# Performance work log

Hardware: AMD Instinct MI355X
Metric: run time of the kernel (lower is better)

Reference implementation:

```python
"""One layer of a hybrid decoder trunk: parallel sliding-window GQA with sinks and HGRN2 branches merged by per-channel sigmoid gates, sandwich RMSNorm, SwiGLU FFN and per-layer input embeddings.

Inputs:  x (BATCH, SEQ, D_MODEL) f32, p (DEPTH, BATCH, SEQ, 256) f32, positions (BATCH, SEQ) int32, plus per-layer parameters stacked on a leading DEPTH axis.
Output:  (BATCH, SEQ, D_MODEL)
"""
import jax, jax.numpy as jnp
from jax import lax
import numpy as np

D_MODEL = 2048
BATCH = 2
SEQ = 8192
DEPTH = 1

PLE_DIM = 256

ATTN_HEADS = 16
ATTN_KV_HEADS = 4
ATTN_HEAD_DIM = 64
ATTN_GROUP = ATTN_HEADS // ATTN_KV_HEADS
ATTN_Q_WIDTH = ATTN_HEADS * ATTN_HEAD_DIM
ATTN_KV_WIDTH = ATTN_KV_HEADS * ATTN_HEAD_DIM
WINDOW = 128
ATTN_BLOCK = 128
ROPE_THETA = 10000.0

HGRN_WIDTH = D_MODEL // 2
HGRN_EXPAND = 128
HGRN_HEADS = HGRN_WIDTH // HGRN_EXPAND
HGRN_DK = HGRN_EXPAND
HGRN_DV = HGRN_WIDTH // HGRN_HEADS
HGRN_CHUNK = 64

D_FF = ((8 * D_MODEL + 3 * 256 - 1) // (3 * 256)) * 256

RMS_EPS = 1e-6

IN_SIZES = (ATTN_Q_WIDTH, ATTN_KV_WIDTH, ATTN_KV_WIDTH,
            HGRN_HEADS * HGRN_DK, HGRN_HEADS * HGRN_DK, HGRN_HEADS * HGRN_DV, HGRN_HEADS * HGRN_DV,
            D_MODEL, D_MODEL)
IN_WIDTH = sum(IN_SIZES)


def rms_norm(x, gain):
    xf = x.astype(jnp.float32)
    y = xf * lax.rsqrt(jnp.mean(xf * xf, axis=-1, keepdims=True) + RMS_EPS)
    return (y * gain.astype(jnp.float32)).astype(x.dtype)


def rotary(t, positions):
    half = t.shape[-1] // 2
    inv_freq = ROPE_THETA ** (-jnp.arange(half, dtype=jnp.float32) / half)
    ang = positions.astype(jnp.float32)[..., None] * inv_freq
    cos = jnp.cos(ang)[:, :, None, :]
    sin = jnp.sin(ang)[:, :, None, :]
    t1 = t[..., :half].astype(jnp.float32)
    t2 = t[..., half:].astype(jnp.float32)
    return jnp.concatenate([t1 * cos - t2 * sin, t2 * cos + t1 * sin], axis=-1).astype(t.dtype)


def sliding_window_attention(q, k, v, sinks):
    B, S, _, D = q.shape
    nb = S // ATTN_BLOCK
    qb = q.reshape(B, nb, ATTN_BLOCK, ATTN_KV_HEADS, ATTN_GROUP, D)

    def band(t):
        tp = jnp.pad(t, ((0, 0), (ATTN_BLOCK, 0), (0, 0), (0, 0)))
        tb = tp.reshape(B, nb + 1, ATTN_BLOCK, ATTN_KV_HEADS, D)
        return jnp.concatenate([tb[:, :-1], tb[:, 1:]], axis=2)

    kb, vb = band(k), band(v)
    scores = jnp.einsum('bnqhgd,bnkhd->bnhgqk', qb, kb,
                        preferred_element_type=jnp.float32) * (D ** -0.5)
    qi = jnp.arange(ATTN_BLOCK)[:, None] + ATTN_BLOCK
    ki = jnp.arange(2 * ATTN_BLOCK)[None, :]
    local = (ki <= qi) & (qi - ki < WINDOW)
    not_pad = (jnp.arange(nb) > 0)[:, None, None] | (ki >= ATTN_BLOCK)[None]
    valid = local[None] & not_pad
    scores = jnp.where(valid[None, :, None, None], scores, -jnp.inf)
    sink = jnp.broadcast_to(
        sinks.astype(jnp.float32).reshape(1, 1, ATTN_KV_HEADS, ATTN_GROUP, 1, 1),
        scores.shape[:-1] + (1,))
    probs = jax.nn.softmax(jnp.concatenate([scores, sink], axis=-1), axis=-1)[..., :-1]
    out = jnp.einsum('bnhgqk,bnkhd->bnqhgd', probs.astype(v.dtype), vb)
    return out.reshape(B, S, ATTN_HEADS * D)


def hgrn2_recurrence(q, f_logit, i, lb):
    B, S = q.shape[0], q.shape[1]
    nc = S // HGRN_CHUNK
    lb = lb.astype(jnp.float32)
    z = f_logit.astype(jnp.float32)
    log_f = jnp.log(lb + (1.0 - lb) * jax.nn.sigmoid(z))
    k = (1.0 - lb) * jax.nn.sigmoid(-z)
    qf = jax.nn.silu(q.astype(jnp.float32)) * (HGRN_DK ** -0.5)
    vf = i.astype(jnp.float32)

    def to_chunks(t):
        return t.reshape(B, nc, HGRN_CHUNK, HGRN_HEADS, t.shape[-1]).transpose(1, 0, 3, 2, 4)

    qc, kc, vc = to_chunks(qf), to_chunks(k), to_chunks(vf)
    bc = jnp.cumsum(to_chunks(log_f), axis=3)
    causal = jnp.tril(jnp.ones((HGRN_CHUNK, HGRN_CHUNK), dtype=bool))

    def step(state, inp):
        q_c, k_c, v_c, b_c = inp
        b_last = b_c[:, :, -1:, :]
        o_inter = jnp.einsum('bhtk,bhkv->bhtv', q_c * jnp.exp(b_c), state)
        diff = b_c[:, :, :, None, :] - b_c[:, :, None, :, :]
        decay = jnp.exp(jnp.where(causal[:, :, None], diff, -jnp.inf))
        scores = jnp.einsum('bhtk,bhsk,bhtsk->bhts', q_c, k_c, decay)
        o_intra = jnp.einsum('bhts,bhsv->bhtv', scores, v_c)
        new_state = (jnp.exp(b_last[:, :, 0, :])[..., None] * state
                     + jnp.einsum('bhsk,bhsv->bhkv', k_c * jnp.exp(b_last - b_c), v_c))
        return new_state, o_inter + o_intra

    state0 = jnp.zeros((B, HGRN_HEADS, HGRN_DK, HGRN_DV), jnp.float32)
    _, o = lax.scan(step, state0, (qc, kc, vc, bc))
    return o.transpose(1, 0, 3, 2, 4).reshape(B, S, HGRN_HEADS, HGRN_DV).astype(q.dtype)


def setup_inputs(seed: int = 0) -> dict:
    key = jax.random.key(seed)
    ks = jax.random.split(key, 20)

    def dense(k, fan_in, fan_out):
        return jax.random.normal(k, (DEPTH, fan_in, fan_out), jnp.float32) * fan_in ** -0.5

    def gain(k, n):
        return 1.0 + 0.02 * jax.random.normal(k, (DEPTH, n), jnp.float32)

    return {
        "x": jax.random.normal(ks[0], (BATCH, SEQ, D_MODEL), jnp.float32),
        "p": jax.random.normal(ks[1], (DEPTH, BATCH, SEQ, PLE_DIM), jnp.float32),
        "positions": jnp.broadcast_to(jnp.arange(SEQ, dtype=jnp.int32), (BATCH, SEQ)),
        "g_mix_pre": gain(ks[2], D_MODEL),
        "w_in": dense(ks[3], D_MODEL, IN_WIDTH),
        "attn_sinks": jax.random.normal(ks[4], (DEPTH, ATTN_HEADS), jnp.float32),
        "hgrn_lb_logits": 0.5 * jax.random.normal(ks[5], (DEPTH + 1, HGRN_HEADS * HGRN_DK), jnp.float32),
        "hgrn_gnorm": gain(ks[6], HGRN_DV),
        "w_attn_branch": dense(ks[7], ATTN_Q_WIDTH, D_MODEL),
        "w_hgrn_branch": dense(ks[8], HGRN_HEADS * HGRN_DV, D_MODEL),
        "w_out": dense(ks[9], D_MODEL, D_MODEL),
        "g_mix_post": gain(ks[10], D_MODEL),
        "g_ffn_pre": gain(ks[11], D_MODEL),
        "w_gate_up": dense(ks[12], D_MODEL, 2 * D_FF),
        "w_down": dense(ks[13], D_FF, D_MODEL),
        "g_ffn_post": gain(ks[14], D_MODEL),
        "g_ple_pre": gain(ks[15], D_MODEL),
        "w_ple_gate": dense(ks[16], D_MODEL, D_MODEL),
        "w_ple_proj": dense(ks[17], PLE_DIM, D_MODEL),
        "g_ple_post": gain(ks[18], D_MODEL),
    }


def reference(x, p, positions, g_mix_pre, w_in, attn_sinks, hgrn_lb_logits, hgrn_gnorm,
              w_attn_branch, w_hgrn_branch, w_out, g_mix_post, g_ffn_pre, w_gate_up, w_down,
              g_ffn_post, g_ple_pre, w_ple_gate, w_ple_proj, g_ple_post):
    B, S, _ = x.shape
    split_at = np.cumsum(IN_SIZES)[:-1].tolist()
    lb_all = jnp.cumsum(jax.nn.softmax(hgrn_lb_logits.astype(jnp.float32), axis=0), axis=0)
    for layer in range(DEPTH):
        h = rms_norm(x, g_mix_pre[layer])
        proj = h @ w_in[layer]
        aq, ak, av, hq, hf, hi, hg, gate_a, gate_b = jnp.split(proj, split_at, axis=-1)

        aq = rotary(aq.reshape(B, S, ATTN_HEADS, ATTN_HEAD_DIM), positions)
        ak = rotary(ak.reshape(B, S, ATTN_KV_HEADS, ATTN_HEAD_DIM), positions)
        av = av.reshape(B, S, ATTN_KV_HEADS, ATTN_HEAD_DIM)
        y_attn = sliding_window_attention(aq, ak, av, attn_sinks[layer])

        o = hgrn2_recurrence(hq.reshape(B, S, HGRN_HEADS, HGRN_DK),
                             hf.reshape(B, S, HGRN_HEADS, HGRN_DK),
                             hi.reshape(B, S, HGRN_HEADS, HGRN_DV),
                             lb_all[layer].reshape(HGRN_HEADS, HGRN_DK))
        o = rms_norm(o, hgrn_gnorm[layer]) * jax.nn.silu(hg.reshape(B, S, HGRN_HEADS, HGRN_DV))
        y_hgrn = o.reshape(B, S, HGRN_HEADS * HGRN_DV)

        merged = (jax.nn.sigmoid(gate_a) * (y_attn @ w_attn_branch[layer])
                  + jax.nn.sigmoid(gate_b) * (y_hgrn @ w_hgrn_branch[layer]))
        x = x + rms_norm(merged @ w_out[layer], g_mix_post[layer])

        h = rms_norm(x, g_ffn_pre[layer])
        gate, up = jnp.split(h @ w_gate_up[layer], 2, axis=-1)
        x = x + rms_norm((jax.nn.silu(gate) * up) @ w_down[layer], g_ffn_post[layer])

        ple_gate = jax.nn.sigmoid(rms_norm(x, g_ple_pre[layer]) @ w_ple_gate[layer])
        e = (p[layer].astype(x.dtype) @ w_ple_proj[layer]) * ple_gate
        x = x + rms_norm(e, g_ple_post[layer])
    return x
```

## Files before the change

kernel.hip:

```cpp
#include <hip/hip_runtime.h>
#include <hip/hip_cooperative_groups.h>
#include <cstdio>
#include <cstdint>
namespace cg = cooperative_groups;

#define LAS __attribute__((address_space(3)))
typedef unsigned short bf16_t;
typedef short bf16x8 __attribute__((ext_vector_type(8)));
typedef short bf16x4 __attribute__((ext_vector_type(4)));
typedef float f32x4 __attribute__((ext_vector_type(4)));
typedef float f32x2 __attribute__((ext_vector_type(2)));
typedef unsigned u32x4 __attribute__((ext_vector_type(4)));
typedef unsigned u32x2 __attribute__((ext_vector_type(2)));

constexpr int T = 16384, SEQ = 8192, DM = 2048, INW = 9728, DFF = 5632, NGU = 11264;
constexpr float RMS_EPS = 1e-6f;
constexpr size_t MiB = 1u << 20;
constexpr size_t WS_LB = 65536;
constexpr size_t WS_WMRG = 1 * MiB, WS_WOUT = 9 * MiB, WS_WGU = 17 * MiB, WS_WDN = 61 * MiB, WS_WPG = 83 * MiB, WS_WPP = 91 * MiB;
constexpr size_t WS_HB = 92 * MiB;
constexpr size_t WS_PB = 156 * MiB;
constexpr size_t WS_ROPE = 164 * MiB;
constexpr size_t WS_DC = 164 * MiB;
constexpr size_t WS_PART = 166 * MiB;
constexpr size_t WS_BIG = 168 * MiB;
constexpr size_t WS_WIN = WS_BIG, WS_Q = 206 * MiB, WS_K = 238 * MiB, WS_VT = 246 * MiB, WS_HQ = 254 * MiB, WS_HZ = 286 * MiB, WS_HVT = 318 * MiB,
                 WS_HG = 350 * MiB, WS_GSA = 382 * MiB, WS_GSB = 446 * MiB, WS_END = 510 * MiB;
constexpr size_t WS_ST = WS_BIG;
constexpr size_t WS_MRG = WS_HQ;
constexpr size_t WS_ACT = 334 * MiB;
constexpr size_t WS_Y1 = WS_BIG;
constexpr size_t WS_Y2 = WS_BIG;
constexpr size_t WS_E0 = 334 * MiB;
constexpr size_t WS_E = WS_BIG;
constexpr size_t WS_X2 = 398 * MiB;
constexpr int LDS_BYTES = 159744;
constexpr int LDS_CTL = LDS_BYTES - 1024;

typedef float f32x2_t_ __attribute__((ext_vector_type(2)));
typedef __bf16 bf16x2_t_ __attribute__((ext_vector_type(2)));
__device__ __forceinline__ unsigned cvtpk_(float lo, float hi) { const f32x2_t_ v = {lo, hi}; const bf16x2_t_ b = __builtin_convertvector(v, bf16x2_t_); return __builtin_bit_cast(unsigned, b); }
__device__ __forceinline__ unsigned f2bf(float f) { return cvtpk_(f, f) & 0xffffu; }
__device__ __forceinline__ float bf2f(unsigned h) { return __builtin_bit_cast(float, h << 16); }
__device__ __forceinline__ unsigned pk2(float lo, float hi) { return cvtpk_(lo, hi); }
__device__ __forceinline__ unsigned f2bf_sw(float f) { unsigned u = __builtin_bit_cast(unsigned, f); return (u + 0x7fffu + ((u >> 16) & 1u)) >> 16; }
__device__ __forceinline__ unsigned pk2_sw(float lo, float hi) { return f2bf_sw(lo) | (f2bf_sw(hi) << 16); }
__device__ __forceinline__ float bflo(unsigned w) { return __builtin_bit_cast(float, w << 16); }
__device__ __forceinline__ float bfhi(unsigned w) { return __builtin_bit_cast(float, w & 0xffff0000u); }
__device__ __forceinline__ float wave_sum(float v) {
#pragma unroll
    for (int o = 1; o < 64; o <<= 1) v += __shfl_xor(v, o);
    return v;
}
__device__ __forceinline__ float sigmoidf_(float x) { return __builtin_amdgcn_rcpf(1.0f + __expf(-x)); }
__device__ __forceinline__ f32x4 mfma16(bf16x8 a, bf16x8 b, f32x4 c) { return __builtin_amdgcn_mfma_f32_16x16x32_bf16(a, b, c, 0, 0, 0); }

namespace pg8 {
constexpr int BM = 256, BK = 64, HALF = 128, HTB = HALF * BK * 2, NXCD = 8, WGM = 8;
__host__ __device__ __forceinline__ int lds_byte(int r, int c) { const int st = (r >> 4) * 2 + (c >> 5), rr = r & 15, cc = c & 31, ob = rr * 64 + cc * 2; return st * 1024 + (ob ^ (((ob >> 9) & 1) << 5)); }
__host__ __device__ __forceinline__ void stage_rc(int b, int& R, int& C) { const int st = b / 1024, sb = b % 1024, swz = sb ^ (((sb >> 9) & 1) << 5); R = (st >> 1) * 16 + swz / 64; C = (st & 1) * 32 + (swz % 64) / 2; }
__host__ __device__ __forceinline__ int perm32(int rho) { const int n = rho >> 4, i = rho & 15; return 8 * (i >> 2) + 4 * n + (i & 3); }

struct Unit { int pm, pn, koff, half; };
struct Gemm { const bf16_t* A; const bf16_t* Bt; int ld; int nt; };

struct StaticOrder {
    int nM, nN, nwg, G, c;
    __device__ void init(int M, int N, int G_, int c_) { nM = M / BM; nN = N / BM; nwg = nM * nN; G = G_; c = c_; }
    __device__ bool next(int i, Unit& u) const {
        const long L = (long)i * G + c; if (L >= nwg) return false;
        int wgid = (int)L; { const int q = nwg / NXCD, r = nwg % NXCD, xcd = wgid % NXCD, off = wgid / NXCD; wgid = (xcd < r ? xcd * (q + 1) : r * (q + 1) + (xcd - r) * q) + off; }
        const int nig = WGM * nN, gid = wgid / nig, fm = gid * WGM, gsz = (nM - fm) < WGM ? (nM - fm) : WGM;
        u.pm = fm + ((wgid % nig) % gsz); u.pn = (wgid % nig) / gsz; u.koff = 0; u.half = 0; return true;
    }
};
struct SplitKOrder {
    StaticOrder b; int kbytes;
    __device__ bool next(int i, Unit& u) const { if (!b.next(i >> 1, u)) return false; u.half = i & 1; u.koff = (i & 1) * kbytes; return true; }
};

__device__ __forceinline__ unsigned cvt_pk_bf16(float lo, float hi) { unsigned r; asm volatile("v_cvt_pk_bf16_f32 %0, %1, %2" : "=v"(r) : "v"(lo), "v"(hi)); return r; }
__device__ __forceinline__ u32x4 pack8(f32x4 a, f32x4 b) { u32x4 w; w.x = cvt_pk_bf16(a[0], a[1]); w.y = cvt_pk_bf16(a[2], a[3]); w.z = cvt_pk_bf16(b[0], b[1]); w.w = cvt_pk_bf16(b[2], b[3]); return w; }

template <class Epi, class Sched>
__device__ __forceinline__ void gemm_phase(LAS unsigned char* lds, const Gemm g, const Sched& S, const Epi& E, int tid_in) {
    int tid_ = tid_in; asm volatile("" : "+v"(tid_));
    const int tid = tid_, wid = __builtin_amdgcn_readfirstlane(tid >> 6), lane = tid & 63, wr = wid >> 2, wc = wid & 3, fr = lane & 15, fq = lane >> 4;
    const int K = g.ld, nt = g.nt;
    unsigned voffA[2], voffB[2];
#pragma unroll
    for (int i = 0; i < 2; ++i) { int R, C; stage_rc(tid * 16 + i * 8192, R, C); const int Rb = (R & ~31) + perm32(R & 31);
        voffA[i] = (unsigned)(R * K + C) * 2u; voffB[i] = (unsigned)(Rb * K + C) * 2u; }
    const size_t kstep = (size_t)(BK * 2);
    const size_t hstep = (size_t)HALF * K * 2;
    const size_t tstep = 2 * hstep;
    const unsigned ldsw = (unsigned)wid * 1024u;
    const int aoff = lds_byte(wr * 64 + fr, fq * 8), boff = lds_byte(wc * 32 + fr, fq * 8);
#define PG8_SA(b, h) (((b) * 2 + (h)) * HTB)
#define PG8_SB(b, h) ((4 + (b) * 2 + (h)) * HTB)
#define PG8_STAGE(bufoff, gbase, voff) do { _Pragma("unroll") for (int _i = 0; _i < 2; ++_i) \
        __builtin_amdgcn_global_load_lds((const unsigned*)((const char*)(gbase) + (voff)[_i]), (LAS unsigned*)(lds + (bufoff) + ldsw + _i * 8192), 16, 0, 0); } while (0)
#define PG8_LDA(dst, b, h) do { _Pragma("unroll") for (int m = 0; m < 4; ++m) _Pragma("unroll") for (int k = 0; k < 2; ++k) dst[m][k] = *(const LAS bf16x8*)(lds + PG8_SA(b, h) + aoff + m * 2048 + k * 1024); } while (0)
#define PG8_LDB(dst, b, h) do { _Pragma("unroll") for (int n = 0; n < 2; ++n) _Pragma("unroll") for (int k = 0; k < 2; ++k) dst[n][k] = *(const LAS bf16x8*)(lds + PG8_SB(b, h) + boff + n * 2048 + k * 1024); } while (0)
#define PG8_MMA(ai, bj, At, Bt) do { __builtin_amdgcn_s_setprio(1); _Pragma("unroll") for (int m = 0; m < 4; ++m) _Pragma("unroll") for (int n = 0; n < 2; ++n) _Pragma("unroll") for (int k = 0; k < 2; ++k) \
        acc[ai][bj][m][n] = __builtin_amdgcn_mfma_f32_16x16x32_bf16(Bt[n][k], At[m][k], acc[ai][bj][m][n], 0, 0, 0); __builtin_amdgcn_s_setprio(0); } while (0)
#define PG8_WAIT_V(n) asm volatile("s_waitcnt vmcnt(" #n ")" ::: "memory")
#define PG8_WAIT_L(n) asm volatile("s_waitcnt lgkmcnt(" #n ")" ::: "memory")
#define PG8_BAR __builtin_amdgcn_s_barrier()
#define PG8_SCHED __builtin_amdgcn_sched_barrier(0)
    Unit cur, nxt; int ui = 0;
    if (!S.next(0, cur)) return;
    f32x4 acc[2][2][4][2];
#pragma unroll
    for (int a = 0; a < 2; ++a)
#pragma unroll
        for (int b = 0; b < 2; ++b)
#pragma unroll
            for (int m = 0; m < 4; ++m)
#pragma unroll
                for (int n = 0; n < 2; ++n) acc[a][b][m][n] = (f32x4){0.f, 0.f, 0.f, 0.f};
    bf16x8 At[4][2], B0[2][2], B1[2][2];
    const char* cA = (const char*)g.A + (size_t)cur.pm * tstep + cur.koff; const char* cB = (const char*)g.Bt + (size_t)cur.pn * tstep + cur.koff;
    PG8_STAGE(PG8_SB(0, 0), cB, voffB); PG8_STAGE(PG8_SB(0, 1), cB + hstep, voffB); PG8_STAGE(PG8_SA(0, 0), cA, voffA); PG8_STAGE(PG8_SA(0, 1), cA + hstep, voffA);
    if (wr == 1) PG8_BAR;
    PG8_WAIT_V(2); PG8_BAR;
    PG8_STAGE(PG8_SB(1, 0), cB + kstep, voffB); PG8_STAGE(PG8_SB(1, 1), cB + hstep + kstep, voffB);
    PG8_WAIT_V(4); PG8_BAR;
    for (;;) {
        const bool has_next = S.next(ui + 1, nxt);
        const char* nA = has_next ? (const char*)g.A + (size_t)nxt.pm * tstep + nxt.koff : cA; const char* nB = has_next ? (const char*)g.Bt + (size_t)nxt.pn * tstep + nxt.koff : cB;
        for (int t = 0; t < nt; t += 2) {
            const bool last = (t == nt - 2);
            const char* a1 = cA + (size_t)(t + 1) * kstep;
            const char* a2 = last ? nA : cA + (size_t)(t + 2) * kstep; const char* b2 = last ? nB : cB + (size_t)(t + 2) * kstep;
            const char* a3 = a2 + kstep; const char* b3 = b2 + kstep;
            PG8_LDB(B0, 0, 0); PG8_LDB(B1, 0, 1); PG8_SCHED; PG8_LDA(At, 0, 0); PG8_STAGE(PG8_SA(1, 0), a1, voffA); PG8_STAGE(PG8_SA(1, 1), a1 + hstep, voffA);
            PG8_WAIT_V(8); PG8_WAIT_L(0); PG8_BAR; PG8_MMA(0, 0, At, B0); PG8_MMA(0, 1, At, B1); PG8_BAR; PG8_SCHED;
            PG8_LDA(At, 0, 1); PG8_STAGE(PG8_SB(0, 0), b2, voffB); PG8_STAGE(PG8_SB(0, 1), b2 + hstep, voffB);
            PG8_WAIT_V(6); PG8_WAIT_L(0); PG8_BAR; PG8_MMA(1, 0, At, B0); PG8_MMA(1, 1, At, B1); PG8_BAR; PG8_SCHED;
            PG8_LDB(B0, 1, 0); PG8_LDB(B1, 1, 1); PG8_SCHED; PG8_LDA(At, 1, 0); PG8_STAGE(PG8_SA(0, 0), a2, voffA); PG8_STAGE(PG8_SA(0, 1), a2 + hstep, voffA);
            PG8_WAIT_V(8); PG8_WAIT_L(0); PG8_BAR; PG8_MMA(0, 0, At, B0); PG8_MMA(0, 1, At, B1); PG8_BAR; PG8_SCHED;
            PG8_LDA(At, 1, 1); PG8_STAGE(PG8_SB(1, 0), b3, voffB); PG8_STAGE(PG8_SB(1, 1), b3 + hstep, voffB);
            PG8_WAIT_V(6); PG8_WAIT_L(0); PG8_BAR; PG8_MMA(1, 0, At, B0); PG8_MMA(1, 1, At, B1); PG8_BAR; PG8_SCHED;
        }
        if (wr == 0) PG8_BAR;
        const bool keep = E(acc, cur, wr, wc, fr, fq);
        if (!has_next) break;
        if (!keep) {
#pragma unroll
            for (int a = 0; a < 2; ++a)
#pragma unroll
                for (int b = 0; b < 2; ++b)
#pragma unroll
                    for (int m = 0; m < 4; ++m)
#pragma unroll
                        for (int n = 0; n < 2; ++n) acc[a][b][m][n] = (f32x4){0.f, 0.f, 0.f, 0.f};
        }
        cur = nxt; cA = nA; cB = nB; ++ui;
        if (wr == 1) PG8_BAR;
    }
    PG8_WAIT_V(0);
    PG8_BAR;
#undef PG8_SA
#undef PG8_SB
#undef PG8_STAGE
#undef PG8_LDA
#undef PG8_LDB
#undef PG8_MMA
#undef PG8_WAIT_V
#undef PG8_WAIT_L
#undef PG8_BAR
#undef PG8_SCHED
}

struct EpiProj {
    unsigned char* ws; LAS unsigned char* lds;
    __device__ __forceinline__ bool operator()(f32x4 (&acc)[2][2][4][2], const Unit& u, int wr, int wc, int fr, int fq) const {
        const int pn = u.pn; const int row0 = u.pm * BM + wr * 64 + fr;
        if (pn < 5) {
            const float* rope = (const float*)(ws + WS_ROPE);
            const bool isq = pn < 4;
            bf16_t* O = (bf16_t*)(ws + (isq ? WS_Q : WS_K)); const int ldo = isq ? 1024 : 256, hcol = isq ? (pn * 4 + wc) * 64 : wc * 64; const float sc = isq ? 0.125f : 1.0f;
#pragma unroll
            for (int ai = 0; ai < 2; ++ai) {
                f32x4 tb[4][4];
#pragma unroll
                for (int m = 0; m < 4; ++m) { const f32x4* rp = (const f32x4*)(rope + (size_t)(row0 + ai * HALF + m * 16) * 64 + 8 * fq); tb[m][0] = rp[0]; tb[m][1] = rp[1]; tb[m][2] = rp[8]; tb[m][3] = rp[9]; }
#pragma unroll
                for (int m = 0; m < 4; ++m) {
                    const int row = row0 + ai * HALF + m * 16;
                    const f32x4 c0 = tb[m][0], c1 = tb[m][1], s0 = tb[m][2], s1 = tb[m][3];
                    const f32x4 x1a = acc[ai][0][m][0], x1b = acc[ai][0][m][1], x2a = acc[ai][1][m][0], x2b = acc[ai][1][m][1];
                    const f32x4 o1a = (x1a * c0 - x2a * s0) * sc, o1b = (x1b * c1 - x2b * s1) * sc;
                    const f32x4 o2a = (x2a * c0 + x1a * s0) * sc, o2b = (x2b * c1 + x1b * s1) * sc;
                    bf16_t* op = O + (size_t)row * ldo + hcol + 8 * fq;
                    *(u32x4*)op = pack8(o1a, o1b); *(u32x4*)(op + 32) = pack8(o2a, o2b);
                }
            }
        } else if (pn == 5 || (pn >= 14 && pn < 18)) {
            bf16_t* O = (bf16_t*)(ws + ((pn == 5) ? WS_VT : WS_HVT + (size_t)(pn - 14) * 256 * T * 2));
            LAS unsigned char* xl = lds + 131072 + (wr * 4 + wc) * 3456;
            const int lane = fr + 16 * fq;
#pragma unroll
            for (int ai = 0; ai < 2; ++ai)
#pragma unroll
                for (int bj = 0; bj < 2; ++bj)
#pragma unroll
                    for (int p = 0; p < 2; ++p) {
#pragma unroll
                        for (int mm = 0; mm < 2; ++mm)
#pragma unroll
                            for (int n = 0; n < 2; ++n)
#pragma unroll
                                for (int i = 0; i < 4; ++i)
                                    *(LAS bf16_t*)(xl + (8 * fq + 4 * n + i) * 80 + (16 * mm + fr) * 2) = (bf16_t)f2bf(acc[ai][bj][2 * p + mm][n][i]);
                        asm volatile("s_waitcnt lgkmcnt(0)" ::: "memory");
#pragma unroll
                        for (int h2 = 0; h2 < 2; ++h2) {
                            const int cl = (lane >> 2) + 16 * h2, chk = lane & 3;
                            const u32x4 v = *(const LAS u32x4*)(xl + cl * 80 + chk * 16);
                            *(u32x4*)(O + (size_t)(bj * HALF + wc * 32 + cl) * T + u.pm * BM + ai * HALF + wr * 64 + 32 * p + 8 * chk) = v;
                        }
                        asm volatile("s_waitcnt lgkmcnt(0)" ::: "memory");
                    }
        } else {
            size_t ooff; int ldo, cb; int mode;
            if (pn < 10) { ooff = WS_HQ; ldo = 1024; cb = (pn - 6) * 256; mode = 3; }
            else if (pn < 14) { ooff = WS_HZ; ldo = 1024; cb = (pn - 10) * 256; mode = 0; }
            else if (pn < 22) { ooff = WS_HG; ldo = 1024; cb = (pn - 18) * 256; mode = 2; }
            else if (pn < 30) { ooff = WS_GSA; ldo = 2048; cb = (pn - 22) * 256; mode = 1; }
            else { ooff = WS_GSB; ldo = 2048; cb = (pn - 30) * 256; mode = 1; }
            bf16_t* O = (bf16_t*)(ws + ooff);
            const float osc = (mode == 3) ? 0.08838834764831845f : 1.0f;
#pragma unroll
            for (int ai = 0; ai < 2; ++ai)
#pragma unroll
                for (int m = 0; m < 4; ++m) {
                    bf16_t* rowp = O + (size_t)(row0 + ai * HALF + m * 16) * ldo + cb + wc * 32 + 8 * fq;
#pragma unroll
                    for (int bj = 0; bj < 2; ++bj) {
                        f32x4 v[2] = {acc[ai][bj][m][0], acc[ai][bj][m][1]};
#pragma unroll
                        for (int n = 0; n < 2; ++n)
#pragma unroll
                            for (int i = 0; i < 4; ++i) { const float x = v[n][i]; const float s = sigmoidf_(x); v[n][i] = (mode == 0) ? x : (mode == 1) ? s : x * s * osc; }
                        *(u32x4*)(rowp + bj * HALF) = pack8(v[0], v[1]);
                    }
                }
        }
        return false;
    }
};
struct EpiMerged {
    const bf16_t *GSA, *GSB; bf16_t* O;
    __device__ __forceinline__ bool operator()(f32x4 (&acc)[2][2][4][2], const Unit& u, int wr, int wc, int fr, int fq) const {
        const int row0 = u.pm * BM + wr * 64 + fr, col0 = u.pn * BM + wc * 32 + 8 * fq;
#pragma unroll
        for (int ai = 0; ai < 2; ++ai) {
            u32x4 gb[4][2], ga[4][2];
#pragma unroll
            for (int m = 0; m < 4; ++m)
#pragma unroll
                for (int bj = 0; bj < 2; ++bj) {
                    const size_t off = (size_t)(row0 + ai * HALF + m * 16) * DM + col0 + bj * HALF;
                    gb[m][bj] = *(const u32x4*)(GSB + off);
                    if (u.half == 0) ga[m][bj] = *(const u32x4*)(GSA + off);
                }
#pragma unroll
            for (int m = 0; m < 4; ++m)
#pragma unroll
                for (int bj = 0; bj < 2; ++bj) {
                    const size_t off = (size_t)(row0 + ai * HALF + m * 16) * DM + col0 + bj * HALF;
                    const u32x4 sb = gb[m][bj];
                    const float fb[8] = {bflo(sb.x), bfhi(sb.x), bflo(sb.y), bfhi(sb.y), bflo(sb.z), bfhi(sb.z), bflo(sb.w), bfhi(sb.w)};
                    if (u.half == 0) {
                        const u32x4 sa = ga[m][bj];
                        const float fa[8] = {bflo(sa.x), bfhi(sa.x), bflo(sa.y), bfhi(sa.y), bflo(sa.z), bfhi(sa.z), bflo(sa.w), bfhi(sa.w)};
#pragma unroll
                        for (int n = 0; n < 2; ++n)
#pragma unroll
                            for (int i = 0; i < 4; ++i) acc[ai][bj][m][n][i] *= fa[4 * n + i] * __builtin_amdgcn_rcpf(fb[4 * n + i]);
                    } else {
                        f32x4 v0, v1;
#pragma unroll
                        for (int i = 0; i < 4; ++i) { v0[i] = acc[ai][bj][m][0][i] * fb[i]; v1[i] = acc[ai][bj][m][1][i] * fb[4 + i]; }
                        *(u32x4*)(O + off) = pack8(v0, v1);
                    }
                }
        }
        return u.half == 0;
    }
};
struct EpiRowSS {
    float* Y; float* part;
    __device__ __forceinline__ bool operator()(f32x4 (&acc)[2][2][4][2], const Unit& u, int wr, int wc, int fr, int fq) const {
        const int row0 = u.pm * BM + wr * 64 + fr, col0 = u.pn * BM + wc * 32 + 8 * fq;
#pragma unroll
        for (int ai = 0; ai < 2; ++ai)
#pragma unroll
            for (int m = 0; m < 4; ++m) {
                const int row = row0 + ai * HALF + m * 16; float ss = 0.f;
#pragma unroll
                for (int bj = 0; bj < 2; ++bj) {
                    const f32x4 v0 = acc[ai][bj][m][0], v1 = acc[ai][bj][m][1];
                    float* yp = Y + (size_t)row * DM + col0 + bj * HALF;
                    *(f32x4*)yp = v0; *(f32x4*)(yp + 4) = v1;
                    ss += (v0[0] * v0[0] + v0[1] * v0[1]) + (v0[2] * v0[2] + v0[3] * v0[3]) + (v1[0] * v1[0] + v1[1] * v1[1]) + (v1[2] * v1[2] + v1[3] * v1[3]);
                }
                ss += __shfl_xor(ss, 16); ss += __shfl_xor(ss, 32);
                if (fq == 0) part[(size_t)row * 32 + u.pn * 4 + wc] = ss;
            }
        return false;
    }
};
struct EpiRowSSb {
    bf16_t* Y; float* part;
    __device__ __forceinline__ bool operator()(f32x4 (&acc)[2][2][4][2], const Unit& u, int wr, int wc, int fr, int fq) const {
        const int row0 = u.pm * BM + wr * 64 + fr, col0 = u.pn * BM + wc * 32 + 8 * fq;
#pragma unroll
        for (int ai = 0; ai < 2; ++ai)
#pragma unroll
            for (int m = 0; m < 4; ++m) {
                const int row = row0 + ai * HALF + m * 16; float ss = 0.f;
#pragma unroll
                for (int bj = 0; bj < 2; ++bj) {
                    const f32x4 v0 = acc[ai][bj][m][0], v1 = acc[ai][bj][m][1];
                    *(u32x4*)(Y + (size_t)row * DM + col0 + bj * HALF) = pack8(v0, v1);
                    ss += (v0[0] * v0[0] + v0[1] * v0[1]) + (v0[2] * v0[2] + v0[3] * v0[3]) + (v1[0] * v1[0] + v1[1] * v1[1]) + (v1[2] * v1[2] + v1[3] * v1[3]);
                }
                ss += __shfl_xor(ss, 16); ss += __shfl_xor(ss, 32);
                if (fq == 0) part[(size_t)row * 32 + u.pn * 4 + wc] = ss;
            }
        return false;
    }
};
struct EpiSwiglu {
    bf16_t* O;
    __device__ __forceinline__ bool operator()(f32x4 (&acc)[2][2][4][2], const Unit& u, int wr, int wc, int fr, int fq) const {
        const int row0 = u.pm * BM + wr * 64 + fr, col0 = u.pn * HALF + wc * 32 + 8 * fq;
#pragma unroll
        for (int ai = 0; ai < 2; ++ai)
#pragma unroll
            for (int m = 0; m < 4; ++m) {
                f32x4 v[2];
#pragma unroll
                for (int n = 0; n < 2; ++n)
#pragma unroll
                    for (int i = 0; i < 4; ++i) { const float gx = acc[ai][0][m][n][i]; v[n][i] = gx * sigmoidf_(gx) * acc[ai][1][m][n][i]; }
                *(u32x4*)(O + (size_t)(row0 + ai * HALF + m * 16) * DFF + col0) = pack8(v[0], v[1]);
            }
        return false;
    }
};
struct EpiE0 {
    bf16_t* E0;
    __device__ __forceinline__ bool operator()(f32x4 (&acc)[2][2][4][2], const Unit& u, int wr, int wc, int fr, int fq) const {
        const int row0 = u.pm * BM + wr * 64 + fr, col0 = u.pn * BM + wc * 32 + 8 * fq;
#pragma unroll
        for (int ai = 0; ai < 2; ++ai)
#pragma unroll
            for (int m = 0; m < 4; ++m)
#pragma unroll
                for (int bj = 0; bj < 2; ++bj)
                    *(u32x4*)(E0 + (size_t)(row0 + ai * HALF + m * 16) * DM + col0 + bj * HALF) = pack8(acc[ai][bj][m][0], acc[ai][bj][m][1]);
        return false;
    }
};
struct EpiPle {
    const bf16_t* E0; bf16_t* Y; float* part;
    __device__ __forceinline__ bool operator()(f32x4 (&acc)[2][2][4][2], const Unit& u, int wr, int wc, int fr, int fq) const {
// ... 362 lines not shown
    if ((++_sp & 255u) == 0u) { if (xb_ld(&(bar)[XB_TMO])) break; if (_sp > XB_SPIN_CAP) { atomicAdd(&(bar)[XB_TMO], 1u); break; } } } } while (0)
__device__ __forceinline__ void xcd_barrier_complete(unsigned* bar, unsigned x, unsigned& nloc, unsigned& nx) {
    const unsigned G = gridDim.x * gridDim.y * gridDim.z;
    unsigned sum, cnt, mine, sp = 0u;
    for (;;) {
        sum = 0u; cnt = 0u; mine = 0u;
#pragma unroll
        for (unsigned j = 0; j < 16; ++j) { const unsigned c = xb_ld(&bar[XB_XCNT(j)]); sum += c; cnt += (c > 0u) ? 1u : 0u; mine = (j == x) ? c : mine; }
        if (sum == G) break;
        __builtin_amdgcn_s_sleep(1);
        if ((++sp & 255u) == 0u) { if (xb_ld(&bar[XB_TMO])) break; if (sp > XB_SPIN_CAP) { atomicAdd(&bar[XB_TMO], 1u); break; } }
    }
    nloc = mine > 0u ? mine : 1u; nx = cnt > 0u ? cnt : 1u;
}
__device__ __forceinline__ void xcd_barrier(unsigned* bar, volatile LAS unsigned* st, bool tid0) {
    asm volatile("s_waitcnt vmcnt(0)" ::: "memory");
    __syncthreads();
    if (tid0) {
        const unsigned x = xb_xcc_id();
        __builtin_amdgcn_s_waitcnt(0);
        unsigned nloc = st[0], nx = st[1];
        if (nloc == 0u) { xcd_barrier_complete(bar, x, nloc, nx); st[0] = nloc; st[1] = nx; }
        const unsigned old = xb_add(&bar[XB_XSUB(x)], 1u);
        const unsigned gen = old / nloc;
        if (old + 1u == (gen + 1u) * nloc) {
            __builtin_amdgcn_fence(__ATOMIC_RELEASE, "agent");
            asm volatile("s_waitcnt vmcnt(0)" ::: "memory");
            const unsigned og = xb_add(&bar[XB_TOP], 1u);
            const unsigned tg = og / nx;
            if (og + 1u == (tg + 1u) * nx) xb_add(&bar[XB_TOPGEN], 1u);
            else XB_SPIN(xb_ld(&bar[XB_TOPGEN]) == tg, bar);
            __builtin_amdgcn_fence(__ATOMIC_ACQUIRE, "agent");
            xb_add(&bar[XB_XGEN(x)], 1u);
            asm volatile("s_waitcnt vmcnt(0)" ::: "memory");
        } else {
            XB_SPIN(xb_ld(&bar[XB_XGEN(x)]) == gen, bar);
            __builtin_amdgcn_fence(__ATOMIC_ACQUIRE, "agent");
            asm volatile("s_waitcnt vmcnt(0)" ::: "memory");
        }
    }
    __syncthreads();
}

__device__ __forceinline__ void counter_barrier(unsigned* cnt, unsigned target, bool tid0) {
    __builtin_amdgcn_fence(__ATOMIC_RELEASE, "agent");
    asm volatile("s_waitcnt vmcnt(0)" ::: "memory");
    __syncthreads();
    if (tid0) {
        __hip_atomic_fetch_add(cnt, 1u, __ATOMIC_RELAXED, __HIP_MEMORY_SCOPE_AGENT);
        while (__hip_atomic_load(cnt, __ATOMIC_RELAXED, __HIP_MEMORY_SCOPE_AGENT) < target) __builtin_amdgcn_s_sleep(2);
    }
    __syncthreads();
    __builtin_amdgcn_fence(__ATOMIC_ACQUIRE, "agent");
    asm volatile("s_waitcnt vmcnt(0)" ::: "memory");
}

#ifndef PHASE_MASK
#define PHASE_MASK 0xFFFFF
#endif
#ifndef REP_MASK
#define REP_MASK 0
#endif
#define PH(k) if constexpr ((PHASE_MASK >> (k)) & 1) _Pragma("nounroll") for (int rep_ = 0; rep_ < ((((REP_MASK) >> (k)) & 1) ? 2 : 1); ++rep_)
constexpr int IT_IN = 32 * 304, IT_GU = 32 * 352, IT_DN = 88 * 64, IT_SQ = 32 * 64, IT_BR = 16 * 64, IT_PP = 4 * 64;
constexpr int IT_REST = IT_DN + 2 * IT_SQ + 2 * IT_BR + IT_PP;
struct Args { const float* in[20]; float* out; unsigned char* ws; };
enum { I_X = 0, I_P, I_POS, I_GMIXPRE, I_WIN, I_SINKS, I_LBL, I_GNORM, I_WATT, I_WHGRN, I_WOUT, I_GMIXPOST, I_GFFNPRE, I_WGU, I_WDN, I_GFFNPOST, I_GPLEPRE, I_WPG, I_WPP, I_GPLEPOST };

__device__ __forceinline__ int my_lane_() { int l; asm volatile("v_mbcnt_lo_u32_b32 %0, -1, 0\n\tv_mbcnt_hi_u32_b32 %0, -1, %0" : "=v"(l)); return l; }
__device__ __forceinline__ void* ldptr(LAS unsigned long long* PT, int k) {
    const unsigned long long v = PT[k];
    const unsigned lo = __builtin_amdgcn_readfirstlane((unsigned)v), hi = __builtin_amdgcn_readfirstlane((unsigned)(v >> 32));
    return (void*)(__attribute__((address_space(1))) void*)(((unsigned long long)hi << 32) | lo);
}
__global__ void __launch_bounds__(512, 2) fwd_megakernel(Args a) {
    extern __shared__ __attribute__((aligned(16))) unsigned char lds_raw[];
    LAS unsigned char* lds = (LAS unsigned char*)lds_raw;
    cg::grid_group grid = cg::this_grid();
    const int G = gridDim.x, bid = blockIdx.x, ngw = G * 8;
    const int wave_s = __builtin_amdgcn_readfirstlane((int)threadIdx.x >> 6);
#define MYLANE my_lane_()
#define MYTID (wave_s * 64 + MYLANE)
#define PH_IDS int tid_l = MYTID; asm volatile("" : "+v"(tid_l)); const int tid = tid_l, lane = tid & 63, wave = __builtin_amdgcn_readfirstlane(tid >> 6), gw = bid * 8 + wave; (void)lane; (void)gw;
    LAS unsigned long long* PT = (LAS unsigned long long*)(lds + LDS_CTL + 64);
    volatile LAS unsigned* XST = (volatile LAS unsigned*)(lds + LDS_CTL);
    if (threadIdx.x == 0) {
#pragma unroll
        for (int i = 0; i < 20; ++i) PT[i] = (unsigned long long)a.in[i];
        PT[20] = (unsigned long long)a.out; PT[21] = (unsigned long long)a.ws;
        XST[0] = 0u; XST[1] = 0u;
        (void)xb_add((unsigned*)a.ws + XB_XCNT(xb_xcc_id()), 1u);
    }
    __syncthreads();
#define GSYNC xcd_barrier((unsigned*)ws, XST, MYTID == 0)
#define LDP(k) ldptr(PT, (k))
#define INF(k) ((const float*)LDP(k))
#define OUTP ((float*)LDP(20))
    unsigned char* ws = (unsigned char*)LDP(21);
#define WIN ((bf16_t*)(ws + WS_WIN))
#define WMRG ((bf16_t*)(ws + WS_WMRG))
#define WOUT ((bf16_t*)(ws + WS_WOUT))
#define WGU ((bf16_t*)(ws + WS_WGU))
#define WDN ((bf16_t*)(ws + WS_WDN))
#define WPG ((bf16_t*)(ws + WS_WPG))
#define WPP ((bf16_t*)(ws + WS_WPP))
#define HB ((bf16_t*)(ws + WS_HB))
#define PB ((bf16_t*)(ws + WS_PB))
#define ROPE ((float*)(ws + WS_ROPE))
#define LB ((float*)(ws + WS_LB))
#define DC ((float*)(ws + WS_DC))
#define PART ((float*)(ws + WS_PART))
#define Qb ((bf16_t*)(ws + WS_Q))
#define Kb ((bf16_t*)(ws + WS_K))
#define VT ((bf16_t*)(ws + WS_VT))
#define HQ ((bf16_t*)(ws + WS_HQ))
#define HZ ((bf16_t*)(ws + WS_HZ))
#define HVT ((bf16_t*)(ws + WS_HVT))
#define HG ((bf16_t*)(ws + WS_HG))
#define GSA ((bf16_t*)(ws + WS_GSA))
#define GSB ((bf16_t*)(ws + WS_GSB))
#define STb ((bf16_t*)(ws + WS_ST))
#define MRG ((bf16_t*)(ws + WS_MRG))
#define ACT ((bf16_t*)(ws + WS_ACT))
#define Y1 ((bf16_t*)(ws + WS_Y1))
#define Y2 ((bf16_t*)(ws + WS_Y2))
#define E0 ((bf16_t*)(ws + WS_E0))
#define EB ((bf16_t*)(ws + WS_E))
#define U ((bf16_t*)OUTP)

    PH(0) { PH_IDS
        LAS float* scr = (LAS float*)(lds + wave * 16384);
        for (int it = gw; it < IT_IN + IT_GU; it += ngw) {
            int r = it;
            if (r < IT_IN) { const int kb = r / 304, nb = r % 304, n0 = 32 * nb; int dr = n0;
                if (n0 < 1280) { const int pn = n0 >> 8, c = n0 & 255, head = c >> 6, hf = (c & 63) >> 5; dr = pn * 256 + 128 * hf + head * 32; }
                transpose_item(INF(I_WIN), INW, WIN, 2048, dr, 64 * kb, 64 * kb, n0, scr, lane); continue; } r -= IT_IN;
            { const int kb = r / 352, nb = r % 352, n0 = 32 * nb; const int up = n0 >= DFF, j = up ? n0 - DFF : n0; const int dr = (j >> 7) * 256 + 128 * up + (j & 127);
                transpose_item(INF(I_WGU), NGU, WGU, 2048, dr, 64 * kb, 64 * kb, n0, scr, lane); }
        }
        for (int m = gw; m < T; m += ngw) rms_row_to_bf16(INF(I_X) + (size_t)m * DM, INF(I_GMIXPRE), HB + (size_t)m * DM, lane);
        const int gt = bid * 512 + tid, ngt = G * 512;
        const int* pos = (const int*)INF(I_POS);
        for (int i = gt; i < T * 32; i += ngt) { const int t = i >> 5, d = i & 31;
            const float invf = powf(10000.0f, -(float)d * (1.0f / 32.0f)); const float ang = (float)pos[t] * invf;
            const double rev = (double)ang * 0.15915494309189535; const float fr = (float)(rev - rint(rev));
            ROPE[(size_t)t * 64 + d] = __builtin_amdgcn_cosf(fr); ROPE[(size_t)t * 64 + 32 + d] = __builtin_amdgcn_sinf(fr); }
        for (int i = gt; i < 1024; i += ngt) { const float l0 = INF(I_LBL)[i], l1 = INF(I_LBL)[1024 + i]; LB[i] = 1.0f / (1.0f + expf(l1 - l0)); }
    }
    GSYNC;
    if (G > (1 << 20)) grid.sync();

    PH(1) {
        pg8::Gemm g{HB, WIN, 2048, 32}; pg8::StaticOrder S; S.init(T, INW, G, bid);
        pg8::EpiProj E{ws, lds};
        pg8::gemm_phase(lds, g, S, E, MYTID);
        const int rem = ((T / 256) * (INW / 256)) % G;
        if (rem == 0 || bid >= rem) { PH_IDS (void)gw;
            LAS float* scr = (LAS float*)(lds + wave * 16384);
            const int first = (rem == 0 ? bid : bid - rem) * 8 + wave, step = (rem == 0 ? G : G - rem) * 8;
            {
                const int gt2 = (rem == 0 ? bid : bid - rem) * 512 + tid, ngt2 = (rem == 0 ? G : G - rem) * 512;
                for (int i = gt2; i < T * 64; i += ngt2) { const f32x4 v = ((const f32x4*)INF(I_P))[i]; u32x2 w; w.x = pk2(v[0], v[1]); w.y = pk2(v[2], v[3]); ((u32x2*)PB)[i] = w; }
            }
            for (int it = first; it < IT_REST; it += step) {
                int r = it;
                if (r < IT_DN) { const int kb = r / 64, nb = r % 64; transpose_item(INF(I_WDN), DM, WDN, DFF, 32 * nb, 64 * kb, 64 * kb, 32 * nb, scr, lane); continue; } r -= IT_DN;
                if (r < IT_SQ) { const int kb = r / 64, nb = r % 64; transpose_item(INF(I_WOUT), DM, WOUT, 2048, 32 * nb, 64 * kb, 64 * kb, 32 * nb, scr, lane); continue; } r -= IT_SQ;
                if (r < IT_SQ) { const int kb = r / 64, nb = r % 64; transpose_item(INF(I_WPG), DM, WPG, 2048, 32 * nb, 64 * kb, 64 * kb, 32 * nb, scr, lane); continue; } r -= IT_SQ;
                if (r < IT_BR) { const int kb = r / 64, nb = r % 64; transpose_item(INF(I_WATT), DM, WMRG, 2048, 32 * nb, 64 * kb, 64 * kb, 32 * nb, scr, lane); continue; } r -= IT_BR;
                if (r < IT_BR) { const int kb = r / 64, nb = r % 64; transpose_item(INF(I_WHGRN), DM, WMRG, 2048, 32 * nb, 1024 + 64 * kb, 64 * kb, 32 * nb, scr, lane); continue; } r -= IT_BR;
                { const int kb = r / 64, nb = r % 64; transpose_item(INF(I_WPP), DM, WPP, 256, 32 * nb, 64 * kb, 64 * kb, 32 * nb, scr, lane); }
            }
        }
    }
    GSYNC;

    PH(2) {
        { PH_IDS (void)wave; attn_units(lds, Qb, Kb, VT, INF(I_SINKS), HB, bid, G, tid); }
        { PH_IDS (void)wave; hgrn_passA_units(lds, HZ, HVT, LB, U, DC, bid, G, tid); }
    }
    GSYNC;

    PH(3) { PH_IDS
        const int gt = bid * 512 + tid, ngt = G * 512;
        for (int item = gt; item < 16 * 128 * 64; item += ngt) {
            const int kp = item & 63, dv = (item >> 6) & 127, bh = item >> 13;
            f32x2 s = {0.f, 0.f};
            const unsigned* up = (const unsigned*)(U + (size_t)bh * 128 * 16384 + (size_t)dv * 128) + kp;
            const f32x2* dp = (const f32x2*)(DC + (size_t)bh * 128 * 128) + kp;
            unsigned* sp = (unsigned*)(STb + (size_t)bh * 128 * 16384 + (size_t)dv * 128) + kp;
#pragma unroll 8
            for (int c = 0; c < 128; ++c) {
                sp[(size_t)c * 8192] = pk2(s[0], s[1]);
                const unsigned ub = up[(size_t)c * 8192]; const f32x2 u = {bflo(ub), bfhi(ub)}, d = dp[(size_t)c * 64];
                s = d * s + u;
            }
        }
    }
    GSYNC;

    PH(4) { PH_IDS
        bf16_t* YC = HB;
        for (int it = bid; it < 2048; it += G) { const int h = it & 7, c = (it >> 3) & 127, b = it >> 10;
            hgrn_passC(lds, HQ, HZ, HVT, HG, LB, STb, INF(I_GNORM), YC, b, c, h, tid); }
    }
    GSYNC;

    PH(5) {
        pg8::Gemm g{HB, WMRG, 2048, 16}; pg8::SplitKOrder S; S.b.init(T, DM, G, bid); S.kbytes = 1024 * 2;
        pg8::EpiMerged E{GSA, GSB, MRG};
        pg8::gemm_phase(lds, g, S, E, MYTID);
    }
    GSYNC;

    PH(6) {
        pg8::Gemm g{MRG, WOUT, 2048, 32}; pg8::StaticOrder S; S.init(T, DM, G, bid);
        pg8::EpiRowSSb E{Y1, PART};
        pg8::gemm_phase(lds, g, S, E, MYTID);
    }
    GSYNC;

    PH(7) { PH_IDS rowpass<false, true>(Y1, PART, INF(I_X), OUTP, INF(I_GMIXPOST), INF(I_GFFNPRE), HB, gw, ngw, lane); }
    GSYNC;

    PH(8) {
        pg8::Gemm g{HB, WGU, 2048, 32}; pg8::StaticOrder S; S.init(T, NGU, G, bid);
        pg8::EpiSwiglu E{ACT};
        pg8::gemm_phase(lds, g, S, E, MYTID);
    }
    GSYNC;

    PH(9) {
        pg8::Gemm g{ACT, WDN, DFF, DFF / 64}; pg8::StaticOrder S; S.init(T, DM, G, bid);
        pg8::EpiRowSSb E{Y2, PART};
        pg8::gemm_phase(lds, g, S, E, MYTID);
    }
    GSYNC;
// ... 42 lines not shown
```

Measured before the change: 2.181 ms.

## Drop LDS transpose staging, interleave gate columns, precompute gate ratio in projection epilogue

```diff
diff --git a/kernel.hip b/kernel.hip
--- a/kernel.hip
+++ b/kernel.hip
@@ -34,8 +34,7 @@
 constexpr size_t WS_E0 = 334 * MiB;
 constexpr size_t WS_E = WS_BIG;
 constexpr size_t WS_X2 = 398 * MiB;
-constexpr int LDS_BYTES = 159744;
-constexpr int LDS_CTL = LDS_BYTES - 1024;
+constexpr int LDS_BYTES = 147456;
 
 typedef float f32x2_t_ __attribute__((ext_vector_type(2)));
 typedef __bf16 bf16x2_t_ __attribute__((ext_vector_type(2)));
@@ -174,7 +173,7 @@
 }
 
 struct EpiProj {
-    unsigned char* ws; LAS unsigned char* lds;
+    unsigned char* ws;
     __device__ __forceinline__ bool operator()(f32x4 (&acc)[2][2][4][2], const Unit& u, int wr, int wc, int fr, int fq) const {
         const int pn = u.pn; const int row0 = u.pm * BM + wr * 64 + fr;
         if (pn < 5) {
@@ -199,31 +198,36 @@
             }
         } else if (pn == 5 || (pn >= 14 && pn < 18)) {
             bf16_t* O = (bf16_t*)(ws + ((pn == 5) ? WS_VT : WS_HVT + (size_t)(pn - 14) * 256 * T * 2));
-            LAS unsigned char* xl = lds + 131072 + (wr * 4 + wc) * 3456;
-            const int lane = fr + 16 * fq;
-#pragma unroll
-            for (int ai = 0; ai < 2; ++ai)
-#pragma unroll
-                for (int bj = 0; bj < 2; ++bj)
-#pragma unroll
-                    for (int p = 0; p < 2; ++p) {
-#pragma unroll
-                        for (int mm = 0; mm < 2; ++mm)
-#pragma unroll
-                            for (int n = 0; n < 2; ++n)
-#pragma unroll
-                                for (int i = 0; i < 4; ++i)
-                                    *(LAS bf16_t*)(xl + (8 * fq + 4 * n + i) * 80 + (16 * mm + fr) * 2) = (bf16_t)f2bf(acc[ai][bj][2 * p + mm][n][i]);
-                        asm volatile("s_waitcnt lgkmcnt(0)" ::: "memory");
-#pragma unroll
-                        for (int h2 = 0; h2 < 2; ++h2) {
-                            const int cl = (lane >> 2) + 16 * h2, chk = lane & 3;
-                            const u32x4 v = *(const LAS u32x4*)(xl + cl * 80 + chk * 16);
-                            *(u32x4*)(O + (size_t)(bj * HALF + wc * 32 + cl) * T + u.pm * BM + ai * HALF + wr * 64 + 32 * p + 8 * chk) = v;
-                        }
-                        asm volatile("s_waitcnt lgkmcnt(0)" ::: "memory");
+#pragma unroll
+            for (int bj = 0; bj < 2; ++bj)
+#pragma unroll
+                for (int n = 0; n < 2; ++n)
+#pragma unroll
+                    for (int i = 0; i < 4; ++i) {
+                        const int col = bj * HALF + wc * 32 + 8 * fq + 4 * n + i;
+                        bf16_t* op = O + (size_t)col * T + row0;
+#pragma unroll
+                        for (int ai = 0; ai < 2; ++ai)
+#pragma unroll
+                            for (int m = 0; m < 4; ++m) op[ai * HALF + m * 16] = (bf16_t)f2bf(acc[ai][bj][m][n][i]);
                     }
         } else {
+            if (pn >= 22) {
+                bf16_t* OR = (bf16_t*)(ws + WS_GSA); bf16_t* OB = (bf16_t*)(ws + WS_GSB);
+#pragma unroll
+                for (int ai = 0; ai < 2; ++ai)
+#pragma unroll
+                    for (int m = 0; m < 4; ++m) {
+                        const size_t o = (size_t)(row0 + ai * HALF + m * 16) * DM + (pn - 22) * HALF + wc * 32 + 8 * fq;
+                        f32x4 r[2], b[2];
+#pragma unroll
+                        for (int n = 0; n < 2; ++n)
+#pragma unroll
+                            for (int i = 0; i < 4; ++i) { const float ea = __expf(-acc[ai][0][m][n][i]), eb = __expf(-acc[ai][1][m][n][i]); b[n][i] = __builtin_amdgcn_rcpf(1.0f + eb); r[n][i] = (1.0f + eb) * __builtin_amdgcn_rcpf(1.0f + ea); }
+                        *(u32x4*)(OR + o) = pack8(r[0], r[1]); *(u32x4*)(OB + o) = pack8(b[0], b[1]);
+                    }
+                return false;
+            }
             size_t ooff; int ldo, cb; int mode;
             if (pn < 10) { ooff = WS_HQ; ldo = 1024; cb = (pn - 6) * 256; mode = 3; }
             else if (pn < 14) { ooff = WS_HZ; ldo = 1024; cb = (pn - 10) * 256; mode = 0; }
@@ -255,37 +259,25 @@
     const bf16_t *GSA, *GSB; bf16_t* O;
     __device__ __forceinline__ bool operator()(f32x4 (&acc)[2][2][4][2], const Unit& u, int wr, int wc, int fr, int fq) const {
         const int row0 = u.pm * BM + wr * 64 + fr, col0 = u.pn * BM + wc * 32 + 8 * fq;
+        const bf16_t* G = (u.half == 0) ? GSA : GSB;
 #pragma unroll
         for (int ai = 0; ai < 2; ++ai) {
-            u32x4 gb[4][2], ga[4][2];
+            u32x4 gv[4][2];
 #pragma unroll
             for (int m = 0; m < 4; ++m)
 #pragma unroll
+                for (int bj = 0; bj < 2; ++bj) gv[m][bj] = *(const u32x4*)(G + (size_t)(row0 + ai * HALF + m * 16) * DM + col0 + bj * HALF);
+#pragma unroll
+            for (int m = 0; m < 4; ++m)
+#pragma unroll
                 for (int bj = 0; bj < 2; ++bj) {
-                    const size_t off = (size_t)(row0 + ai * HALF + m * 16) * DM + col0 + bj * HALF;
-                    gb[m][bj] = *(const u32x4*)(GSB + off);
-                    if (u.half == 0) ga[m][bj] = *(const u32x4*)(GSA + off);
-                }
-#pragma unroll
-            for (int m = 0; m < 4; ++m)
-#pragma unroll
-                for (int bj = 0; bj < 2; ++bj) {
-                    const size_t off = (size_t)(row0 + ai * HALF + m * 16) * DM + col0 + bj * HALF;
-                    const u32x4 sb = gb[m][bj];
-                    const float fb[8] = {bflo(sb.x), bfhi(sb.x), bflo(sb.y), bfhi(sb.y), bflo(sb.z), bfhi(sb.z), bflo(sb.w), bfhi(sb.w)};
-                    if (u.half == 0) {
-                        const u32x4 sa = ga[m][bj];
-                        const float fa[8] = {bflo(sa.x), bfhi(sa.x), bflo(sa.y), bfhi(sa.y), bflo(sa.z), bfhi(sa.z), bflo(sa.w), bfhi(sa.w)};
-#pragma unroll
-                        for (int n = 0; n < 2; ++n)
-#pragma unroll
-                            for (int i = 0; i < 4; ++i) acc[ai][bj][m][n][i] *= fa[4 * n + i] * __builtin_amdgcn_rcpf(fb[4 * n + i]);
-                    } else {
-                        f32x4 v0, v1;
-#pragma unroll
-                        for (int i = 0; i < 4; ++i) { v0[i] = acc[ai][bj][m][0][i] * fb[i]; v1[i] = acc[ai][bj][m][1][i] * fb[4 + i]; }
-                        *(u32x4*)(O + off) = pack8(v0, v1);
-                    }
+                    const u32x4 gw = gv[m][bj];
+                    const float fg[8] = {bflo(gw.x), bfhi(gw.x), bflo(gw.y), bfhi(gw.y), bflo(gw.z), bfhi(gw.z), bflo(gw.w), bfhi(gw.w)};
+#pragma unroll
+                    for (int n = 0; n < 2; ++n)
+#pragma unroll
+                        for (int i = 0; i < 4; ++i) acc[ai][bj][m][n][i] *= fg[4 * n + i];
+                    if (u.half != 0) *(u32x4*)(O + (size_t)(row0 + ai * HALF + m * 16) * DM + col0 + bj * HALF) = pack8(acc[ai][bj][m][0], acc[ai][bj][m][1]);
                 }
         }
         return u.half == 0;
@@ -814,8 +806,8 @@
 #define MYLANE my_lane_()
 #define MYTID (wave_s * 64 + MYLANE)
 #define PH_IDS int tid_l = MYTID; asm volatile("" : "+v"(tid_l)); const int tid = tid_l, lane = tid & 63, wave = __builtin_amdgcn_readfirstlane(tid >> 6), gw = bid * 8 + wave; (void)lane; (void)gw;
-    LAS unsigned long long* PT = (LAS unsigned long long*)(lds + LDS_CTL + 64);
-    volatile LAS unsigned* XST = (volatile LAS unsigned*)(lds + LDS_CTL);
+    LAS unsigned long long* PT = (LAS unsigned long long*)(lds + 146432 + 64);
+    volatile LAS unsigned* XST = (volatile LAS unsigned*)(lds + 146432);
     if (threadIdx.x == 0) {
 #pragma unroll
         for (int i = 0; i < 20; ++i) PT[i] = (unsigned long long)a.in[i];
@@ -866,6 +858,7 @@
             int r = it;
             if (r < IT_IN) { const int kb = r / 304, nb = r % 304, n0 = 32 * nb; int dr = n0;
                 if (n0 < 1280) { const int pn = n0 >> 8, c = n0 & 255, head = c >> 6, hf = (c & 63) >> 5; dr = pn * 256 + 128 * hf + head * 32; }
+                else if (n0 >= 5632) { const int isb = n0 >= 7680, jj = isb ? n0 - 7680 : n0 - 5632; dr = 5632 + (jj >> 7) * 256 + 128 * isb + (jj & 127); }
                 transpose_item(INF(I_WIN), INW, WIN, 2048, dr, 64 * kb, 64 * kb, n0, scr, lane); continue; } r -= IT_IN;
             { const int kb = r / 352, nb = r % 352, n0 = 32 * nb; const int up = n0 >= DFF, j = up ? n0 - DFF : n0; const int dr = (j >> 7) * 256 + 128 * up + (j & 127);
                 transpose_item(INF(I_WGU), NGU, WGU, 2048, dr, 64 * kb, 64 * kb, n0, scr, lane); }
@@ -884,7 +877,7 @@
 
     PH(1) {
         pg8::Gemm g{HB, WIN, 2048, 32}; pg8::StaticOrder S; S.init(T, INW, G, bid);
-        pg8::EpiProj E{ws, lds};
+        pg8::EpiProj E{ws};
         pg8::gemm_phase(lds, g, S, E, MYTID);
         const int rem = ((T / 256) * (INW / 256)) % G;
         if (rem == 0 || bid >= rem) { PH_IDS (void)gw;
```

After: 2.159 ms. About the same (-1.0%).
